# Kernel tuning notes

Hardware: AMD Instinct MI355X
Metric: run time of the kernel (lower is better)

Reference implementation:

```python
"""One layer of a hybrid decoder trunk with parallel head groups (Hymba-style).

Per layer (pre-RMSNorm everywhere, plain residual adds):
  x = x + 0.5 * SwiGLU_1(RMSNorm(x))                       # macaron half-step FFN (before mixing)
  h = RMSNorm(x)
  [attn_q|attn_k|attn_v|m_q|m_k|m_v|m_o|m_i|m_f] = h @ W_in  # ONE combined input projection
  y_A = differential attention (4 heads, NoPE, causal, 128-query blocks)
  y_B = mLSTM matrix memory (4 heads, causal conv on q/k, exp input gate,
        sigmoid forget gate, max stabiliser, chunkwise-parallel scan)
  x = x + concat(y_A, y_B) @ W_out                         # ONE output projection
  x = x + 0.5 * SwiGLU_2(RMSNorm(x))                       # macaron half-step FFN (after mixing)
out = RMSNorm_final(x)

Inputs: x (BATCH, SEQ, D_MODEL) float32 plus per-layer parameters stacked on a
leading DEPTH axis. Output: (BATCH, SEQ, D_MODEL).
"""
import math
import jax, jax.numpy as jnp
from jax import lax
import numpy as np

D_MODEL = 2048
BATCH = 1
SEQ = 16384
DEPTH = 1

D_MIX = D_MODEL
A_HEADS = 4
A_HEAD_DIM = 128
A_VDIM = 2 * A_HEAD_DIM
A_WIDTH = A_HEADS * A_VDIM
Q_BLOCK = 128
M_HEADS = 4
M_QK_DIM = 128
M_VDIM = 256
M_WIDTH = M_HEADS * M_VDIM
M_CHUNK = 128
CONV_K = 4
GATE_CAP = 15.0
D_FF = 256 * ((8 * D_MODEL // 3 + 255) // 256)
EPS = 1e-6

SPLIT_SIZES = [
    A_HEADS * 2 * A_HEAD_DIM,
    A_HEADS * 2 * A_HEAD_DIM,
    A_WIDTH,
    M_HEADS * M_QK_DIM,
    M_HEADS * M_QK_DIM,
    M_WIDTH,
    M_WIDTH,
    M_HEADS,
    M_HEADS,
]
N_IN = sum(SPLIT_SIZES)


def rmsnorm(x, g):
    x32 = x.astype(jnp.float32)
    y = x32 * lax.rsqrt(jnp.mean(x32 * x32, axis=-1, keepdims=True) + EPS)
    return (y * g.astype(jnp.float32)).astype(x.dtype)


def swiglu(h, w_gate, w_up, w_down):
    return (jax.nn.silu(h @ w_gate) * (h @ w_up)) @ w_down


def diff_attention(q, k, v, lam, head_gain, lam_init):
    B, S = q.shape[0], q.shape[1]
    nb = S // Q_BLOCK
    q = q * (A_HEAD_DIM ** -0.5)
    qb = q.reshape(B, nb, Q_BLOCK, A_HEADS, 2, A_HEAD_DIM).transpose(1, 0, 2, 3, 4, 5)
    kpos = jnp.arange(S)

    def block(args):
        qi, i = args
        s = jnp.einsum('bqhcd,bkhcd->bhcqk', qi, k).astype(jnp.float32)
        qpos = i * Q_BLOCK + jnp.arange(Q_BLOCK)
        mask = kpos[None, :] <= qpos[:, None]
        a = jax.nn.softmax(jnp.where(mask, s, -jnp.inf), axis=-1)
        w = a[:, :, 0] - lam * a[:, :, 1]
        return jnp.einsum('bhqk,bkhe->bqhe', w.astype(v.dtype), v)

    o = lax.map(block, (qb, jnp.arange(nb)))
    o = o.transpose(1, 0, 2, 3, 4).reshape(B, S, A_HEADS, A_VDIM)
    o = rmsnorm(o, head_gain) * (1.0 - lam_init)
    return o.reshape(B, S, A_WIDTH)


def causal_dwconv(x, w, b):
    y = lax.conv_general_dilated(
        x, w.astype(x.dtype), window_strides=(1,), padding=[(CONV_K - 1, 0)],
        dimension_numbers=('NWC', 'WIO', 'NWC'), feature_group_count=x.shape[-1])
    return y + b.astype(x.dtype)


def mlstm_chunkwise(q, k, v, i_pre, f_pre):
    B, S = q.shape[0], q.shape[1]
    nc = S // M_CHUNK
    L = M_CHUNK
    q = q.astype(jnp.float32) * (M_QK_DIM ** -0.5)
    k = k.astype(jnp.float32)
    v = v.astype(jnp.float32)

    def to_chunks(t):
        return t.reshape(B, nc, L, M_HEADS, t.shape[-1]).transpose(1, 0, 3, 2, 4)

    def gate_chunks(t):
        return t.reshape(B, nc, L, M_HEADS).transpose(1, 0, 3, 2)

    log_f = jax.nn.log_sigmoid(f_pre)
    xs = (to_chunks(q), to_chunks(k), to_chunks(v), gate_chunks(i_pre), gate_chunks(log_f))
    tri = jnp.tril(jnp.ones((L, L), dtype=bool))

    def step(carry, inp):
        C, n, m = carry
        qc, kc, vc, ig, lf = inp
        b = jnp.cumsum(lf, axis=-1)
        d_log = b[..., :, None] - b[..., None, :] + ig[..., None, :]
        d_log = jnp.where(tri, d_log, -jnp.inf)
        inter = b + m[..., None]
        m_t = jnp.maximum(inter, jnp.max(d_log, axis=-1))
        s_w = jnp.einsum('bhtd,bhsd->bhts', qc, kc) * jnp.exp(d_log - m_t[..., None])
        g = jnp.exp(inter - m_t)
        num = g[..., None] * jnp.einsum('bhtd,bhde->bhte', qc, C) + jnp.einsum('bhts,bhse->bhte', s_w, vc)
        den = g * jnp.einsum('bhtd,bhd->bht', qc, n) + jnp.sum(s_w, axis=-1)
        den = jnp.maximum(jnp.abs(den), jnp.exp(-m_t))
        h = num / den[..., None]
        b_last = b[..., -1]
        w_log = b_last[..., None] - b + ig
        m_new = jnp.maximum(b_last + m, jnp.max(w_log, axis=-1))
        ws = jnp.exp(w_log - m_new[..., None])
        g_state = jnp.exp(b_last + m - m_new)
        C_new = g_state[..., None, None] * C + jnp.einsum('bhs,bhsd,bhse->bhde', ws, kc, vc)
        n_new = g_state[..., None] * n + jnp.einsum('bhs,bhsd->bhd', ws, kc)
        return (C_new, n_new, m_new), h

    init = (jnp.zeros((B, M_HEADS, M_QK_DIM, M_VDIM), jnp.float32),
            jnp.zeros((B, M_HEADS, M_QK_DIM), jnp.float32),
            jnp.zeros((B, M_HEADS), jnp.float32))
    _, h = lax.scan(step, init, xs)
    return h.transpose(1, 0, 3, 2, 4).reshape(B, S, M_HEADS, M_VDIM)


def setup_inputs(seed: int = 0) -> dict:
    key = jax.random.key(seed)
    ks = jax.random.split(key, 24)
    f32 = jnp.float32

    def nrm(k, shape, scale):
        return jax.random.normal(k, shape, f32) * scale

    def gain(k, shape):
        return 1.0 + 0.02 * jax.random.normal(k, shape, f32)

    f_bias = jnp.linspace(3.0, 6.0, M_HEADS, dtype=f32)[None, :] + nrm(ks[13], (DEPTH, M_HEADS), 0.1)
    return {
        'x': nrm(ks[0], (BATCH, SEQ, D_MODEL), 1.0),
        'ffn1_norm': gain(ks[1], (DEPTH, D_MODEL)),
        'ffn1_w_gate': nrm(ks[2], (DEPTH, D_MODEL, D_FF), D_MODEL ** -0.5),
        'ffn1_w_up': nrm(ks[3], (DEPTH, D_MODEL, D_FF), D_MODEL ** -0.5),
        'ffn1_w_down': nrm(ks[4], (DEPTH, D_FF, D_MODEL), D_FF ** -0.5),
        'mix_norm': gain(ks[5], (DEPTH, D_MODEL)),
        'w_in': nrm(ks[6], (DEPTH, D_MODEL, N_IN), D_MODEL ** -0.5),
        'lam_q1': nrm(ks[7], (DEPTH, A_HEAD_DIM), 0.1),
        'lam_k1': nrm(ks[8], (DEPTH, A_HEAD_DIM), 0.1),
        'lam_q2': nrm(ks[9], (DEPTH, A_HEAD_DIM), 0.1),
        'lam_k2': nrm(ks[10], (DEPTH, A_HEAD_DIM), 0.1),
        'attn_head_norm': gain(ks[11], (DEPTH, A_HEADS, A_VDIM)),
        'conv_w': nrm(ks[12], (DEPTH, CONV_K, 1, 2 * M_HEADS * M_QK_DIM), CONV_K ** -0.5),
        'conv_b': nrm(ks[14], (DEPTH, 2 * M_HEADS * M_QK_DIM), 0.01),
        'b_igate': nrm(ks[15], (DEPTH, M_HEADS), 0.1),
        'b_fgate': f_bias,
        'mlstm_head_norm': gain(ks[16], (DEPTH, M_HEADS, M_VDIM)),
        'w_out': nrm(ks[17], (DEPTH, D_MIX, D_MODEL), D_MIX ** -0.5),
        'ffn2_norm': gain(ks[18], (DEPTH, D_MODEL)),
        'ffn2_w_gate': nrm(ks[19], (DEPTH, D_MODEL, D_FF), D_MODEL ** -0.5),
        'ffn2_w_up': nrm(ks[20], (DEPTH, D_MODEL, D_FF), D_MODEL ** -0.5),
        'ffn2_w_down': nrm(ks[21], (DEPTH, D_FF, D_MODEL), D_FF ** -0.5),
        'final_norm': gain(ks[22], (D_MODEL,)),
    }


def reference(x, ffn1_norm, ffn1_w_gate, ffn1_w_up, ffn1_w_down, mix_norm, w_in,
              lam_q1, lam_k1, lam_q2, lam_k2, attn_head_norm, conv_w, conv_b,
              b_igate, b_fgate, mlstm_head_norm, w_out, ffn2_norm, ffn2_w_gate,
              ffn2_w_up, ffn2_w_down, final_norm):
    B, S, _ = x.shape
    split_idx = list(np.cumsum(SPLIT_SIZES)[:-1])
    for l in range(DEPTH):
        x = x + 0.5 * swiglu(rmsnorm(x, ffn1_norm[l]), ffn1_w_gate[l], ffn1_w_up[l], ffn1_w_down[l])

        h = rmsnorm(x, mix_norm[l])
        a_q, a_k, a_v, m_q, m_k, m_v, m_o, m_i, m_f = jnp.split(h @ w_in[l], split_idx, axis=-1)

        lam_init = 0.8 - 0.6 * math.exp(-0.3 * l)
        lam = (jnp.exp(jnp.sum(lam_q1[l].astype(jnp.float32) * lam_k1[l].astype(jnp.float32)))
               - jnp.exp(jnp.sum(lam_q2[l].astype(jnp.float32) * lam_k2[l].astype(jnp.float32)))
               + lam_init)
        y_a = diff_attention(
            a_q.reshape(B, S, A_HEADS, 2, A_HEAD_DIM),
            a_k.reshape(B, S, A_HEADS, 2, A_HEAD_DIM),
            a_v.reshape(B, S, A_HEADS, A_VDIM),
            lam, attn_head_norm[l], lam_init)

        qk = jax.nn.silu(causal_dwconv(jnp.concatenate([m_q, m_k], axis=-1), conv_w[l], conv_b[l]))
        mq, mk = jnp.split(qk, 2, axis=-1)
        i_pre = m_i.astype(jnp.float32) + b_igate[l].astype(jnp.float32)
        f_pre = m_f.astype(jnp.float32) + b_fgate[l].astype(jnp.float32)
        i_pre = GATE_CAP * jnp.tanh(i_pre / GATE_CAP)
        f_pre = GATE_CAP * jnp.tanh(f_pre / GATE_CAP)
        hm = mlstm_chunkwise(
            mq.reshape(B, S, M_HEADS, M_QK_DIM),
            mk.reshape(B, S, M_HEADS, M_QK_DIM),
            m_v.reshape(B, S, M_HEADS, M_VDIM),
            i_pre, f_pre)
        hm = rmsnorm(hm, mlstm_head_norm[l]).reshape(B, S, M_WIDTH).astype(x.dtype)
        y_b = hm * jax.nn.sigmoid(m_o)

        x = x + jnp.concatenate([y_a, y_b], axis=-1) @ w_out[l]

        x = x + 0.5 * swiglu(rmsnorm(x, ffn2_norm[l]), ffn2_w_gate[l], ffn2_w_up[l], ffn2_w_down[l])
    return rmsnorm(x, final_norm)
```

## Files before the change

### kernel.hip

```cpp
#include <hip/hip_runtime.h>
#include <hip/hip_bf16.h>
#include <hip/hip_cooperative_groups.h>
#include <cstdio>
#include <cstdint>
namespace cg = cooperative_groups;

#ifndef MK_SPLIT
#define MK_SPLIT 0
#endif

namespace pg8 {
#define PG8_LAS __attribute__((address_space(3)))
typedef unsigned short bf16_t;
typedef short bf16x8 __attribute__((ext_vector_type(8)));
typedef float f32x4 __attribute__((ext_vector_type(4)));
typedef unsigned u32x4 __attribute__((ext_vector_type(4)));
constexpr int BM = 256, BK = 64, HALF = 128, HTB = HALF * BK * 2  , STAGE_BYTES = 8 * HTB, NXCD = 8, WGM = 8;

__host__ __device__ __forceinline__ int lds_byte(int r, int c) { const int st = (r >> 4) * 2 + (c >> 5), rr = r & 15, cc = c & 31, ob = rr * 64 + cc * 2; return st * 1024 + (ob ^ (((ob >> 9) & 1) << 5)); }
__host__ __device__ __forceinline__ void stage_rc(int b, int& R, int& C) { const int st = b / 1024, sb = b % 1024, swz = sb ^ (((sb >> 9) & 1) << 5); R = (st >> 1) * 16 + swz / 64; C = (st & 1) * 32 + (swz % 64) / 2; }
__host__ __device__ __forceinline__ int perm32(int rho) { const int n = rho >> 4, i = rho & 15; return 8 * (i >> 2) + 4 * n + (i & 3); }

struct Unit { int pm, pn; };
struct Gemm { const bf16_t* A; const bf16_t* Bt; int M, N, K; };
// ... 437 lines not shown
__device__ __forceinline__ void attn2_block(const A2Ref& c, char* lds, const int mk_wave) {
    const int lane = (int)(__builtin_amdgcn_mbcnt_hi(~0u, __builtin_amdgcn_mbcnt_lo(~0u, 0u)) & 63u), wid = mk_wave & 7, tid = wid * 64 + lane, r32 = lane & 31, hi = lane >> 5, rg = wid & 3, vh = wid >> 2;
    char* V_lds = lds + A2_V; char* K_lds = lds + A2_K; char* X = lds + A2_X + rg * A2_XS;
    float* XA = (float*)(X + 4096); float* XM = XA + 32; float* XL = XA + 64;
    const int NT = (c.P0 + 127) / 64 + 1;
    const int qlo = c.P0 + rg * 32, qm = qlo + r32 - 4 * hi;
    const int sr = tid >> 4, sc = (tid & 15) * 8, vst0 = v_st(sr, sc), vst1 = v_st(32 + sr, sc), kws = KSWZ(sr, sc * 2);
    const int vb0 = (int)(uintptr_t)V_lds + vh * SHM_V + v_rd_base(lane);
    bf16x8 qr[8];
#pragma unroll
    for (int d0 = 0; d0 < 8; ++d0) qr[d0] = load8<bf16>(c.Q + (size_t)(rg * 32 + r32) * 128 + d0 * 16 + hi * 8);
    float m_reg = -1e30f, l_reg = 0.f; f32x16 o[4] = {};
    bf16x8 sk0, sk1, sa0, sa1, sb0, sb1;
#define A2_LOAD(kb) do { const size_t ro_ = (size_t)((kb) + sr) * 128 + sc; sk0 = load8<bf16>(c.K + ro_); sk1 = load8<bf16>(c.K + ro_ + 32 * 128); \
        sa0 = load8<bf16>(c.V0 + ro_); sa1 = load8<bf16>(c.V0 + ro_ + 32 * 128); sb0 = load8<bf16>(c.V1 + ro_); sb1 = load8<bf16>(c.V1 + ro_ + 32 * 128); } while (0)
#define A2_WRITE(buf) do { *(bf16x8*)(K_lds + (buf) * SHM_K + kws) = sk0; *(bf16x8*)(K_lds + (buf) * SHM_K + kws + 32 * 256) = sk1; \
        *(bf16x8*)(V_lds + (buf) * 2 * SHM_V + vst0) = sa0; *(bf16x8*)(V_lds + (buf) * 2 * SHM_V + vst1) = sa1; \
        *(bf16x8*)(V_lds + (buf) * 2 * SHM_V + SHM_V + vst0) = sb0; *(bf16x8*)(V_lds + (buf) * 2 * SHM_V + SHM_V + vst1) = sb1; } while (0)
#define A2_VMW() asm volatile("s_waitcnt vmcnt(0)" ::: "memory")
#define A2_STEP(t, B) do { const bool more_ = (t) + 1 < NT; if (more_) A2_LOAD(((t) + 1) * 64); \
        bf16x8 pa0, pa1, pa2, pa3; \
        if (vh == (B)) { f32x16 p0, p1; float mn, alpha; \
            qkt<(B), false>(p0, p1, K_lds, r32, hi, qr, true); \
            if (64 * (t) + 63 > qlo) mask_tile(p0, p1, qm - 64 * (t), 16384u); \
            partialSM(p0, p1, m_reg, mn, alpha); finishSM(p0, p1, alpha, l_reg, pa0, pa1, pa2, pa3); \
            *(bf16x8*)(X + lane * 16) = pa0; *(bf16x8*)(X + 1024 + lane * 16) = pa1; *(bf16x8*)(X + 2048 + lane * 16) = pa2; *(bf16x8*)(X + 3072 + lane * 16) = pa3; \
            if (hi == 0) { XA[r32] = alpha; XM[r32] = m_reg; XL[r32] = l_reg; } } \
        __syncthreads(); \
        if (vh != (B)) { pa0 = *(const bf16x8*)(X + lane * 16); pa1 = *(const bf16x8*)(X + 1024 + lane * 16); pa2 = *(const bf16x8*)(X + 2048 + lane * 16); pa3 = *(const bf16x8*)(X + 3072 + lane * 16); \
            m_reg = XM[r32]; l_reg = XL[r32]; } \
        { const float a_ = XA[r32]; if (__any(a_ < 1.f)) { \
            _Pragma("unroll") for (int d_ = 0; d_ < 4; ++d_) _Pragma("unroll") for (int r = 0; r < 16; ++r) o[d_][r] *= XA[crow(r, hi)]; } } \
        pv_tile<2 * (B), false>(o, vb0, pa0, pa1, pa2, pa3, true); \
        if (more_) { A2_VMW(); A2_WRITE((B) ^ 1); } \
        __syncthreads(); } while (0)
    A2_LOAD(0); A2_VMW(); A2_WRITE(0); __syncthreads();
    for (int t = 0; t < NT; t += 2) { A2_STEP(t, 0); A2_STEP(t + 1, 1); }
    float rli[16];
#pragma unroll
    for (int r = 0; r < 16; ++r) rli[r] = __builtin_amdgcn_rcpf(XL[crow(r, hi)]);
    bf16* Ow = c.O + (size_t)(rg * 32) * LDO + vh * 128;
#pragma unroll
    for (int r = 0; r < 16; ++r) { const int orow = crow(r, hi);
#pragma unroll
        for (int d0 = 0; d0 < 4; ++d0) { const float v = o[d0][r] * rli[r]; const float vn = __shfl_xor(v, 1);
            if ((r32 & 1) == 0) *(unsigned*)(Ow + (size_t)orow * LDO + d0 * 32 + r32) = cvtpk(v, vn); } }
    __syncthreads();
#undef A2_LOAD
#undef A2_WRITE
#undef A2_VMW
#undef A2_STEP
}

constexpr int A3_XS = 4096 + 2 * 384;
constexpr int A3_LDS = A2_X + 4 * A3_XS;
__device__ __forceinline__ void attn3_block(const A2Ref& c, char* lds, const int mk_wave) {
    int lane_ = (int)(__builtin_amdgcn_mbcnt_hi(~0u, __builtin_amdgcn_mbcnt_lo(~0u, 0u)) & 63u); asm volatile("" : "+v"(lane_));
    const int lane = lane_ & 63, wid = mk_wave & 7, tid = wid * 64 + lane, r32 = lane & 31, hi = lane >> 5, rg = wid & 3, vh = wid >> 2;
    char* V_lds = lds + A2_V; char* K_lds = lds + A2_K; char* X = lds + A2_X + rg * A3_XS;
    float* XS = (float*)(X + 4096);
    const int NT = (c.P0 + 127) / 64 + 1;
    const int qlo = c.P0 + rg * 32, qm = qlo + r32 - 4 * hi;
    const int sr = tid >> 4, sc = (tid & 15) * 8, vst0 = v_st(sr, sc), vst1 = v_st(32 + sr, sc), kws = KSWZ(sr, sc * 2);
    const int vb0 = (int)(uintptr_t)V_lds + vh * SHM_V + v_rd_base(lane);
    bf16x8 qr[8];
#pragma unroll
    for (int d0 = 0; d0 < 8; ++d0) qr[d0] = load8<bf16>(c.Q + (size_t)(rg * 32 + r32) * 128 + d0 * 16 + hi * 8);
    float m_reg = -1e30f, l_reg = 0.f; f32x16 o[4] = {};
    bf16x8 sk0, sk1, sa0, sa1, sb0, sb1, pa0, pa1, pa2, pa3;
    const unsigned so = (unsigned)(sr * 128 + sc) * 2u;
#define A3_G(base, kb, rows) (*(const bf16x8*)((const char*)((base) + (size_t)((kb) + (rows)) * 128) + so))
#define A3_LOADK(kb) do { sk0 = A3_G(c.K, kb, 0); sk1 = A3_G(c.K, kb, 32); } while (0)
#define A3_LOADV(kb) do { sa0 = A3_G(c.V0, kb, 0); sa1 = A3_G(c.V0, kb, 32); sb0 = A3_G(c.V1, kb, 0); sb1 = A3_G(c.V1, kb, 32); } while (0)
#define A3_WRITEK(buf) do { *(bf16x8*)(K_lds + (buf) * SHM_K + kws) = sk0; *(bf16x8*)(K_lds + (buf) * SHM_K + kws + 32 * 256) = sk1; } while (0)
#define A3_WRITEV(buf) do { *(bf16x8*)(V_lds + (buf) * 2 * SHM_V + vst0) = sa0; *(bf16x8*)(V_lds + (buf) * 2 * SHM_V + vst1) = sa1; \
        *(bf16x8*)(V_lds + (buf) * 2 * SHM_V + SHM_V + vst0) = sb0; *(bf16x8*)(V_lds + (buf) * 2 * SHM_V + SHM_V + vst1) = sb1; } while (0)
#define A3_VMW() asm volatile("s_waitcnt vmcnt(0)" ::: "memory")
#define A3_SOFTMAX_PUBLISH(T, PS) do { float mn_, alpha_; \
        if (64 * (T) + 63 > qlo) mask_tile(p0, p1, qm - 64 * (T), 16384u); \
        partialSM(p0, p1, m_reg, mn_, alpha_); finishSM(p0, p1, alpha_, l_reg, pa0, pa1, pa2, pa3); \
        *(bf16x8*)(X + lane * 16) = pa0; *(bf16x8*)(X + 1024 + lane * 16) = pa1; *(bf16x8*)(X + 2048 + lane * 16) = pa2; *(bf16x8*)(X + 3072 + lane * 16) = pa3; \
        if (hi == 0) { XS[(PS) * 96 + r32] = alpha_; XS[(PS) * 96 + 32 + r32] = m_reg; XS[(PS) * 96 + 64 + r32] = l_reg; } } while (0)
    A3_LOADK(0); A3_LOADV(0); A3_VMW(); A3_WRITEK(0); A3_WRITEV(0); A3_LOADK(64); A3_VMW(); A3_WRITEK(1);
    __syncthreads();
    if (vh == 0) { f32x16 p0, p1; qkt<0, false>(p0, p1, K_lds, r32, hi, qr, true); A3_SOFTMAX_PUBLISH(0, 0); }
    __syncthreads();
#define A3_STEP(t, B) do { const bool more1_ = (t) + 1 < NT, more2_ = (t) + 2 < NT; \
        f32x16 p0, p1; \
        if (vh != (B) && more1_) { qkt<(B) ^ 1, false>(p0, p1, K_lds, r32, hi, qr, true); } \
        SBAR(); \
        if (more2_) A3_LOADK(((t) + 2) * 64); if (more1_) A3_LOADV(((t) + 1) * 64); \
        if (vh != (B)) { pa0 = *(const bf16x8*)(X + lane * 16); pa1 = *(const bf16x8*)(X + 1024 + lane * 16); pa2 = *(const bf16x8*)(X + 2048 + lane * 16); pa3 = *(const bf16x8*)(X + 3072 + lane * 16); \
            m_reg = XS[(B) * 96 + 32 + r32]; l_reg = XS[(B) * 96 + 64 + r32]; } \
        { const float a_ = XS[(B) * 96 + r32]; if (__any(a_ < 1.f)) { \
            _Pragma("unroll") for (int d_ = 0; d_ < 4; ++d_) _Pragma("unroll") for (int r = 0; r < 16; ++r) o[d_][r] *= XS[(B) * 96 + crow(r, hi)]; } } \
        pv_tile<2 * (B), false>(o, vb0, pa0, pa1, pa2, pa3, true); \
        SBAR(); \
        if (vh != (B) && more1_) A3_SOFTMAX_PUBLISH((t) + 1, (B) ^ 1); \
        if (more1_) { A3_VMW(); if (more2_) A3_WRITEK(B); A3_WRITEV((B) ^ 1); } \
        __syncthreads(); } while (0)
    for (int t = 0; t < NT; t += 2) { A3_STEP(t, 0); A3_STEP(t + 1, 1); }
    float rli[16];
#pragma unroll
    for (int r = 0; r < 16; ++r) rli[r] = __builtin_amdgcn_rcpf(XS[96 + 64 + crow(r, hi)]);
    bf16* Ow = c.O + (size_t)(rg * 32) * LDO + vh * 128;
#pragma unroll
    for (int r = 0; r < 16; ++r) { const int orow = crow(r, hi);
#pragma unroll
        for (int d0 = 0; d0 < 4; ++d0) { const float v = o[d0][r] * rli[r]; const float vn = __shfl_xor(v, 1);
            if ((r32 & 1) == 0) *(unsigned*)(Ow + (size_t)orow * LDO + d0 * 32 + r32) = cvtpk(v, vn); } }
    __syncthreads();
#undef A3_G
#undef A3_LOADK
#undef A3_LOADV
#undef A3_WRITEK
#undef A3_WRITEV
#undef A3_VMW
#undef A3_SOFTMAX_PUBLISH
#undef A3_STEP
}

}

constexpr int S_ = 16384, DM = 2048, FF = 5632, NIN = 6152, NINP = 6144, PLD = 3072;
constexpr int NWAVES = 8, NTHR = 512;
constexpr int C_MQ = 0, C_MK = 512, C_MV = 1024, C_MO = 2048;
constexpr size_t MiB = 1u << 20, KiB = 1u << 10;
constexpr size_t WS_ROWSS1 = 0, WS_ROWSS2 = 64 * KiB, WS_SC = 192 * KiB  , WS_DN = 256 * KiB, WS_GATES = 512 * KiB;
constexpr size_t WS_BAR = 128 * KiB;
constexpr size_t WS_WGU = 1 * MiB, WS_WD = 45 * MiB, WS_WIN = 67 * MiB, WS_WOUT = 92 * MiB;
constexpr size_t WS_XN = 100 * MiB;
constexpr size_t WS_BIG = 164 * MiB;
constexpr size_t WS_Y = 356 * MiB;
constexpr size_t WS_CT = 420 * MiB;
constexpr size_t WS_QC = 452 * MiB, WS_KC = 468 * MiB;
constexpr size_t WS_NST = 484 * MiB;
constexpr size_t WS_GW = 484 * MiB + 512 * KiB;
constexpr size_t WS_END = 485 * MiB;
constexpr int LDS_BYTES = 147456;

#define LAS __attribute__((address_space(3)))
typedef unsigned short bfu;
typedef unsigned v4u __attribute__((ext_vector_type(4)));
typedef unsigned v2u __attribute__((ext_vector_type(2)));
typedef float f32x4 __attribute__((ext_vector_type(4)));
typedef short bf16x8 __attribute__((ext_vector_type(8)));
#define MFMA16(a, b, c) __builtin_amdgcn_mfma_f32_16x16x32_bf16(a, b, c, 0, 0, 0)
#define LDS_WAIT() asm volatile("s_waitcnt lgkmcnt(0)" ::: "memory")
__device__ __forceinline__ unsigned f2bf(float f) { unsigned u = __builtin_bit_cast(unsigned, f); return (u + 0x7fffu + ((u >> 16) & 1u)) >> 16; }
__device__ __forceinline__ unsigned pk2(float lo, float hi) { return f2bf(lo) | (f2bf(hi) << 16); }
__device__ __forceinline__ float bf2f(unsigned b) { return __builtin_bit_cast(float, b << 16); }
__device__ __forceinline__ int mk_lane() { return (int)(__builtin_amdgcn_mbcnt_hi(~0u, __builtin_amdgcn_mbcnt_lo(~0u, 0u)) & 63u); }
__device__ __forceinline__ float wave_sum(float v) {
#pragma unroll
    for (int o = 1; o < 64; o <<= 1) v += __shfl_xor(v, o);
    return v;
}
__device__ __forceinline__ float silu(float x) { return x / (1.0f + __expf(-x)); }

__device__ __forceinline__ void cvt_item(const float* __restrict__ W, int ldw, int ncols, const float* __restrict__ gain, bfu* WT, int K, int dst_row0, int k0, int n0, LAS float* scr, int lane) {
    const int nq = (lane & 15) * 4, kr = lane >> 4, n = n0 + nq;
#pragma unroll 8
    for (int i = 0; i < 16; ++i) { const int kk = 4 * i + kr; f32x4 v = (f32x4){0.f, 0.f, 0.f, 0.f};
        if (n < ncols) v = *(const f32x4*)(W + (size_t)(k0 + kk) * ldw + n);
        if (gain) v = v * gain[k0 + kk];
        LAS float* d = scr + kk * 65 + nq; d[0] = v[0]; d[1] = v[1]; d[2] = v[2]; d[3] = v[3]; }
    LDS_WAIT(); asm volatile("" ::: "memory");
    const int c = lane & 7;
#pragma unroll
    for (int j = 0; j < 8; ++j) { const int nn = (lane >> 3) + 8 * j; const LAS float* s = scr + (8 * c) * 65 + nn;
        v4u o; o.x = pk2(s[0 * 65], s[1 * 65]); o.y = pk2(s[2 * 65], s[3 * 65]); o.z = pk2(s[4 * 65], s[5 * 65]); o.w = pk2(s[6 * 65], s[7 * 65]);
        *(v4u*)(WT + (size_t)(dst_row0 + nn) * K + k0 + 8 * c) = o; }
    LDS_WAIT(); asm volatile("" ::: "memory");
}
// ... 276 lines not shown
#pragma unroll
    for (int nt = 0; nt < 16; ++nt)
#pragma unroll
        for (int j = 0; j < 4; ++j) HS[(16 * wid + 4 * fq + j) * 260 + 16 * nt + fr] = num[nt][j] * ssq[j];
    __syncthreads();
    for (int task = tid; task < 4096; task += NTHR) {
        const int r = task >> 5, c8 = (task & 31) * 8; const size_t row = (size_t)(row0 + r);
        const f32x4 h0 = *(const LAS f32x4*)(HS + r * 260 + c8), h1 = *(const LAS f32x4*)(HS + r * 260 + c8 + 4);
        const f32x4 g0 = *(const f32x4*)(hgain + h * 256 + c8), g1 = *(const f32x4*)(hgain + h * 256 + c8 + 4);
        const v4u mo = *(const v4u*)(PROJ + row * PLD + C_MO + h * 256 + c8);
        v4u o;
        o.x = pk2(h0[0] * g0[0] / (1.0f + __expf(-bf2f(mo.x & 0xffffu))), h0[1] * g0[1] / (1.0f + __expf(-bf2f(mo.x >> 16))));
        o.y = pk2(h0[2] * g0[2] / (1.0f + __expf(-bf2f(mo.y & 0xffffu))), h0[3] * g0[3] / (1.0f + __expf(-bf2f(mo.y >> 16))));
        o.z = pk2(h1[0] * g1[0] / (1.0f + __expf(-bf2f(mo.z & 0xffffu))), h1[1] * g1[1] / (1.0f + __expf(-bf2f(mo.z >> 16))));
        o.w = pk2(h1[2] * g1[2] / (1.0f + __expf(-bf2f(mo.w & 0xffffu))), h1[3] * g1[3] / (1.0f + __expf(-bf2f(mo.w >> 16))));
        *(v4u*)(Y + row * DM + 1024 + h * 256 + c8) = o;
    }
    __syncthreads();
}

__device__ __forceinline__ att::BlockRef<att::bf16, att::bf16> att_ref(int i, int pass, const bfu* PROJ, bfu* OATT) {
    int ph, x;
    if (gridDim.x == 256) { ph = ((i >> 8) & 1) * 8 + (blockIdx.x & 7); x = blockIdx.x >> 3; }
    else { ph = (i >> 5) & 15; x = i & 31; }
    const int qb = pass ? 63 - x : x, h = ph >> 2, c = (ph >> 1) & 1, vh = ph & 1;
    att::BlockRef<att::bf16, att::bf16> r;
    constexpr size_t MSZ = (size_t)16384 * 128;
    r.Q = (const att::bf16*)(PROJ + (size_t)(2 * h + c) * MSZ + (size_t)qb * 256 * 128);
    r.K = (const att::bf16*)(PROJ + (size_t)(8 + 2 * h + c) * MSZ);
    r.V = (const att::bf16*)(PROJ + (size_t)(16 + 2 * h + vh) * MSZ);
    r.O = (att::bf16*)(OATT + (size_t)qb * 256 * 2048 + h * 512 + c * 256 + vh * 128);
    r.P0 = qb * 256;
    return r;
}
__device__ __forceinline__ void attn_phase(char* lds, const bfu* PROJ, bfu* OATT, const int TOTAL, const int mk_wave) {
    using namespace att;
    int i = blockIdx.x; if (i >= TOTAL) return;
    int pass = 0;
    BlockRef<bf16, bf16> cur = att_ref(i, 0, PROJ, OATT);
    Seam<bf16> S;
    causal_swa_prime<bf16, bf16>(cur, S_, lds, S, mk_wave);
    for (;;) {
        const bool more_pass = pass == 0, more_item = i + (int)gridDim.x < TOTAL, last = !more_pass && !more_item;
        int in_ = i, passn = pass + 1;
        if (!more_pass) { passn = 0; in_ = more_item ? i + (int)gridDim.x : i; }
        const BlockRef<bf16, bf16> nxt = last ? cur : att_ref(in_, passn, PROJ, OATT);
        causal_swa_block<bf16, bf16>(cur, nxt, S_, S_, lds, S, mk_wave);
        if (last) break;
        cur = nxt; i = in_; pass = passn;
    }
}

#ifndef ATTN2
#define ATTN2 2
#endif
__device__ __forceinline__ att::A2Ref att2_ref(int i, int pass, const bfu* PROJ, bfu* OATT) {
    int hc, x;
    if (gridDim.x == 256) { hc = blockIdx.x & 7; x = ((i >> 8) & 1) * 32 + (blockIdx.x >> 3); }
    else { hc = (i >> 6) & 7; x = i & 63; }
    const int qb = pass ? 127 - x : x, h = hc >> 1, c = hc & 1;
    constexpr size_t MSZ = (size_t)16384 * 128;
    att::A2Ref r;
    r.Q = (const att::bf16*)(PROJ + (size_t)(2 * h + c) * MSZ + (size_t)qb * 128 * 128);
    r.K = (const att::bf16*)(PROJ + (size_t)(8 + 2 * h + c) * MSZ);
    r.V0 = (const att::bf16*)(PROJ + (size_t)(16 + 2 * h) * MSZ); r.V1 = (const att::bf16*)(PROJ + (size_t)(16 + 2 * h + 1) * MSZ);
    r.O = (att::bf16*)(OATT + (size_t)qb * 128 * 2048 + h * 512 + c * 256);
    r.P0 = qb * 128;
    return r;
}
__device__ __forceinline__ void attn2_phase(char* lds, const bfu* PROJ, bfu* OATT, const int TOTAL, const int mk_wave) {
    for (int i = blockIdx.x; i < TOTAL; i += gridDim.x)
        for (int pass = 0; pass < 2; ++pass) { const att::A2Ref r = att2_ref(i, pass, PROJ, OATT); if (ATTN2 == 2) att::attn3_block(r, lds, mk_wave); else att::attn2_block(r, lds, mk_wave); }
}

__global__ void __launch_bounds__(NTHR, 2) mega_fwd(Args args) {
    extern __shared__ __attribute__((aligned(16))) unsigned char lds_raw[];
    LAS unsigned char* lds = (LAS unsigned char*)lds_raw;
    const int wave = __builtin_amdgcn_readfirstlane((int)threadIdx.x >> 6);
    const int G = gridDim.x, gw = blockIdx.x * NWAVES + wave, NGW = G * NWAVES;
#define AS4 __attribute__((address_space(4)))
#define PH_BEGIN int koff_ = 0; asm volatile("" : "+s"(koff_)); const AS4 char* kp_ = (const AS4 char*)__builtin_amdgcn_kernarg_segment_ptr() + koff_; \
    unsigned char* ws = *(unsigned char* const AS4*)(kp_ + 192); float* out = *(float* const AS4*)(kp_ + 184); (void)out; (void)ws; const int lane = mk_lane(), tid = wave * 64 + lane; (void)tid; (void)lane;
#define KIN(i) (*(const float* const AS4*)(kp_ + 8 * (i)))
#define Wgu ((bfu*)(ws + WS_WGU))
#define Wd ((bfu*)(ws + WS_WD))
#define Win ((bfu*)(ws + WS_WIN))
#define Wout ((bfu*)(ws + WS_WOUT))
#define XN ((bfu*)(ws + WS_XN))
#define BIG ((bfu*)(ws + WS_BIG))
#define Y ((bfu*)(ws + WS_Y))
#define CT ((bfu*)(ws + WS_CT))
#define QC ((bfu*)(ws + WS_QC))
#define KC ((bfu*)(ws + WS_KC))
#define NST ((float*)(ws + WS_NST))
#define rowss1 ((float*)(ws + WS_ROWSS1))
#define rowss2 ((float*)(ws + WS_ROWSS2))
#define SC ((float*)(ws + WS_SC))
#define DN ((float*)(ws + WS_DN))
#define GATES ((float*)(ws + WS_GATES))
#define DELTA ((float*)(ws + WS_XN))
#define OATT ((bfu*)(ws + WS_XN))
#define PROJM (BIG + (size_t)24 * 16384 * 128)
    const int lo = args.ph_lo, hi = args.ph_hi;
    if (hi - lo > 1) {
        if (wave == 0 && mk_lane() == 0) { volatile LAS unsigned* st = (volatile LAS unsigned*)(lds + LDS_BYTES - 64); st[0] = 0u; st[1] = 0u;
            (void)xb_add(&((unsigned*)(args.ws + WS_BAR))[XB_XCNT(xb_xcc_id())], 1u); }
        __syncthreads();
    }
#ifndef PHMASK
#define PHMASK 0xfff
#endif
#define IN(k) (((PHMASK >> (k)) & 1) && lo <= (k) && (k) < hi)
#ifndef PROBE_MASK
#define PROBE_MASK 0
#endif
#define NREP(k) (((PROBE_MASK >> (k)) & 1) ? 2 : 1)
#define STAGGER_DELAY(N) do { const int sn_ = (int)((blockIdx.x >> 3) & 3) * (N); for (int sd_ = 0; sd_ < sn_; ++sd_) __builtin_amdgcn_s_sleep(85); } while (0)
#define SYNC(k) do { if (IN(k) && IN((k) + 1)) { if (lo < 0) cg::this_grid().sync();     \
        { int kb_ = 0; asm volatile("" : "+s"(kb_)); unsigned char* wsb_ = *(unsigned char* const AS4*)((const AS4 char*)__builtin_amdgcn_kernarg_segment_ptr() + kb_ + 192); \
               xcd_barrier((unsigned*)(wsb_ + WS_BAR), (volatile LAS unsigned*)(lds + LDS_BYTES - 64), wave == 0 && mk_lane() == 0); \
               if ((PROBE_MASK >> 14) & 1) xcd_barrier((unsigned*)(wsb_ + WS_BAR), (volatile LAS unsigned*)(lds + LDS_BYTES - 64), wave == 0 && mk_lane() == 0); } } } while (0)

    if (IN(0)) for (int rep_ = 0; rep_ < NREP(0); ++rep_) { PH_BEGIN
        const float* x = KIN(0);
        LAS float* scr = (LAS float*)(lds + wave * 16640);
// ... 146 lines not shown
```

Baseline: 4.175 ms.

## Add attn4 block variant with register-staged K/V prefetch and split softmax

Adds a new attention block kernel, attn4_block, and makes it the default through ATTN2=3. It prefetches the next K/V tile into registers while computing the current one, and it splits the 64 key columns across two wave groups that exchange row maxima and probabilities through LDS. It also uses a lazy rescale threshold to skip alpha updates and packs P with permlane32_swap. The extra __syncthreads per step and the higher register pressure could offset the overlap gains.

Measured after the change: 4.101 ms. About the same (-1.8%).

```diff
diff --git a/kernel.hip b/kernel.hip
--- a/kernel.hip
+++ b/kernel.hip
@@ -581,6 +581,89 @@
 #undef A3_STEP
 }
 
+constexpr int A4_XS = 4096 + 512;
+constexpr int A4_AL = A2_X + 4 * A4_XS;
+constexpr int A4_LDS = A4_AL + 8 * 128;
+__device__ __forceinline__ void attn4_block(const A2Ref& c, char* lds, const int mk_wave) {
+    int lane_ = (int)(__builtin_amdgcn_mbcnt_hi(~0u, __builtin_amdgcn_mbcnt_lo(~0u, 0u)) & 63u); asm volatile("" : "+v"(lane_));
+    const int lane = lane_ & 63, wid = mk_wave & 7, tid = wid * 64 + lane, r32 = lane & 31, hi = lane >> 5, rg = wid & 3, vh = wid >> 2;
+    char* V_lds = lds + A2_V; char* K_lds = lds + A2_K; char* X = lds + A2_X + rg * A4_XS;
+    float* XM = (float*)(X + 4096); float* XL = XM + 64; float* AL = (float*)(lds + A4_AL + wid * 128);
+    const int NT = (c.P0 + 127) / 64 + 1;
+    const int qlo = c.P0 + rg * 32, qm = qlo + r32 - 4 * hi;
+    const int sr = tid >> 4, sc = (tid & 15) * 8, vst0 = v_st(sr, sc), vst1 = v_st(32 + sr, sc), kws = KSWZ(sr, sc * 2);
+    const unsigned so = (unsigned)(sr * 128 + sc) * 2u;
+    const int vb0 = (int)(uintptr_t)V_lds + vh * SHM_V + v_rd_base(lane);
+    bf16x8 qr[8];
+#pragma unroll
+    for (int d0 = 0; d0 < 8; ++d0) qr[d0] = load8<bf16>(c.Q + (size_t)(rg * 32 + r32) * 128 + d0 * 16 + hi * 8);
+    float m_reg = -1e30f, l_reg = 0.f; f32x16 o[4] = {};
+    bf16x8 sk0, sk1, sa0, sa1, sb0, sb1;
+    constexpr float C2 = 1.4426950408889634f * SCALE;
+#define A4_G(base, kb, rows) (*(const bf16x8*)((const char*)((base) + (size_t)((kb) + (rows)) * 128) + so))
+#define A4_LOAD(kb) do { sk0 = A4_G(c.K, kb, 0); sk1 = A4_G(c.K, kb, 32); sa0 = A4_G(c.V0, kb, 0); sa1 = A4_G(c.V0, kb, 32); sb0 = A4_G(c.V1, kb, 0); sb1 = A4_G(c.V1, kb, 32); } while (0)
+#define A4_WRITE(buf) do { *(bf16x8*)(K_lds + (buf) * SHM_K + kws) = sk0; *(bf16x8*)(K_lds + (buf) * SHM_K + kws + 32 * 256) = sk1; \
+        *(bf16x8*)(V_lds + (buf) * 2 * SHM_V + vst0) = sa0; *(bf16x8*)(V_lds + (buf) * 2 * SHM_V + vst1) = sa1; \
+        *(bf16x8*)(V_lds + (buf) * 2 * SHM_V + SHM_V + vst0) = sb0; *(bf16x8*)(V_lds + (buf) * 2 * SHM_V + SHM_V + vst1) = sb1; } while (0)
+#define A4_VMW() asm volatile("s_waitcnt vmcnt(0)" ::: "memory")
+#define A4_PK(P, B_, OUT) do { unsigned a0_ = cvtpk(P[B_+0], P[B_+1]), a1_ = cvtpk(P[B_+2], P[B_+3]), b0_ = cvtpk(P[B_+4], P[B_+5]), b1_ = cvtpk(P[B_+6], P[B_+7]); \
+        auto r0_ = __builtin_amdgcn_permlane32_swap(a0_, b0_, false, false); auto r1_ = __builtin_amdgcn_permlane32_swap(a1_, b1_, false, false); \
+        u32x4 w_ = {r0_[0], r1_[0], r0_[1], r1_[1]}; OUT = *reinterpret_cast<bf16x8*>(&w_); } while (0)
+    A4_LOAD(0); A4_VMW(); A4_WRITE(0); A4_LOAD(64);
+    __syncthreads();
+#define A4_STEP(t, B) do { \
+        f32x16 p = f32x16{}; \
+        { const char* kb_[4]; \
+          _Pragma("unroll") for (int dd = 0; dd < 4; ++dd) kb_[dd] = K_lds + (B) * SHM_K + vh * (32 * 256) + KSWZ(r32, (dd * 16 + hi * 8) * 2); \
+          _Pragma("unroll") for (int d0 = 0; d0 < 8; ++d0) { const bf16x8 b_ = *reinterpret_cast<const bf16x8*>(kb_[d0 & 3] + (d0 >> 2) * 128); p = __builtin_amdgcn_mfma_f32_32x32x16_bf16(b_, qr[d0], p, 0, 0, 0); } } \
+        if (64 * (t) + 32 * vh + 31 > qlo) { const int dq_ = qm - 64 * (t) - 32 * vh; \
+            _Pragma("unroll") for (int r = 0; r < 16; ++r) { const int cc_ = (r & 3) + 8 * (r >> 2); if ((unsigned)(dq_ - cc_) >= 16384u) p[r] = -__builtin_inff(); } } \
+        float pmax_ = p[0]; \
+        _Pragma("unroll") for (int r = 1; r < 16; ++r) pmax_ = fmaxf(pmax_, p[r]); \
+        { auto rr_ = __builtin_amdgcn_permlane32_swap(__float_as_uint(pmax_), __float_as_uint(pmax_), false, false); pmax_ = fmaxf(__uint_as_float(rr_[0]), __uint_as_float(rr_[1])); } \
+        if (hi == 0) XM[vh * 32 + r32] = pmax_; \
+        __syncthreads(); \
+        if ((t) + 1 < NT) { A4_VMW(); A4_WRITE((B) ^ 1); if ((t) + 2 < NT) A4_LOAD(((t) + 2) * 64); } \
+        pmax_ = fmaxf(pmax_, XM[(vh ^ 1) * 32 + r32]); \
+        float mn_, alpha_; \
+        if (__builtin_expect(__all((pmax_ - m_reg) * SCALE <= THR), 1)) { mn_ = m_reg; alpha_ = 1.f; } \
+        else { mn_ = fmaxf(m_reg, pmax_); alpha_ = __builtin_amdgcn_exp2f((m_reg - mn_) * C2); m_reg = mn_; } \
+        { const float mnL_ = -mn_ * C2; float ps_ = 0.f; \
+          _Pragma("unroll") for (int r = 0; r < 16; ++r) { p[r] = __builtin_amdgcn_exp2f(fmaf(p[r], C2, mnL_)); ps_ += p[r]; } \
+          auto rr_ = __builtin_amdgcn_permlane32_swap(__float_as_uint(ps_), __float_as_uint(ps_), false, false); ps_ = __uint_as_float(rr_[0]) + __uint_as_float(rr_[1]); \
+          l_reg = l_reg * alpha_ + ps_; } \
+        bf16x8 pa0, pa1, pa2, pa3, pm0_, pm1_; \
+        A4_PK(p, 0, pm0_); A4_PK(p, 8, pm1_); \
+        *(bf16x8*)(X + vh * 2048 + lane * 16) = pm0_; *(bf16x8*)(X + vh * 2048 + 1024 + lane * 16) = pm1_; \
+        if (hi == 0) AL[r32] = alpha_; \
+        __syncthreads(); \
+        { const bf16x8 po0_ = *(const bf16x8*)(X + (vh ^ 1) * 2048 + lane * 16), po1_ = *(const bf16x8*)(X + (vh ^ 1) * 2048 + 1024 + lane * 16); \
+          if (vh == 0) { pa0 = pm0_; pa1 = pm1_; pa2 = po0_; pa3 = po1_; } else { pa0 = po0_; pa1 = po1_; pa2 = pm0_; pa3 = pm1_; } } \
+        if (__any(alpha_ < 1.f)) { \
+            _Pragma("unroll") for (int d_ = 0; d_ < 4; ++d_) _Pragma("unroll") for (int r = 0; r < 16; ++r) o[d_][r] *= AL[crow(r, hi)]; } \
+        pv_tile<2 * (B), false>(o, vb0, pa0, pa1, pa2, pa3, true); \
+    } while (0)
+    for (int t = 0; t < NT; t += 2) { A4_STEP(t, 0); A4_STEP(t + 1, 1); }
+    if (hi == 0) XL[vh * 32 + r32] = l_reg;
+    __syncthreads();
+    float rli[16];
+#pragma unroll
+    for (int r = 0; r < 16; ++r) rli[r] = __builtin_amdgcn_rcpf(XL[crow(r, hi)] + XL[32 + crow(r, hi)]);
+    bf16* Ow = c.O + (size_t)(rg * 32) * LDO + vh * 128;
+#pragma unroll
+    for (int r = 0; r < 16; ++r) { const int orow = crow(r, hi);
+#pragma unroll
+        for (int d0 = 0; d0 < 4; ++d0) { const float v = o[d0][r] * rli[r]; const float vn = __shfl_xor(v, 1);
+            if ((r32 & 1) == 0) *(unsigned*)(Ow + (size_t)orow * LDO + d0 * 32 + r32) = cvtpk(v, vn); } }
+    __syncthreads();
+#undef A4_G
+#undef A4_LOAD
+#undef A4_WRITE
+#undef A4_VMW
+#undef A4_PK
+#undef A4_STEP
+}
+
 }
 
 constexpr int S_ = 16384, DM = 2048, FF = 5632, NIN = 6152, NINP = 6144, PLD = 3072;
@@ -963,7 +1046,7 @@
 }
 
 #ifndef ATTN2
-#define ATTN2 2
+#define ATTN2 3
 #endif
 __device__ __forceinline__ att::A2Ref att2_ref(int i, int pass, const bfu* PROJ, bfu* OATT) {
     int hc, x;
@@ -981,7 +1064,7 @@
 }
 __device__ __forceinline__ void attn2_phase(char* lds, const bfu* PROJ, bfu* OATT, const int TOTAL, const int mk_wave) {
     for (int i = blockIdx.x; i < TOTAL; i += gridDim.x)
-        for (int pass = 0; pass < 2; ++pass) { const att::A2Ref r = att2_ref(i, pass, PROJ, OATT); if (ATTN2 == 2) att::attn3_block(r, lds, mk_wave); else att::attn2_block(r, lds, mk_wave); }
+        for (int pass = 0; pass < 2; ++pass) { const att::A2Ref r = att2_ref(i, pass, PROJ, OATT); if (ATTN2 == 3) att::attn4_block(r, lds, mk_wave); else if (ATTN2 == 2) att::attn3_block(r, lds, mk_wave); else att::attn2_block(r, lds, mk_wave); }
 }
 
 __global__ void __launch_bounds__(NTHR, 2) mega_fwd(Args args) {
```

## Split attention QK across both wave halves with per-half softmax and lazy rescale

Applied to the files above, without the earlier changes.

Replaces the attn3 attention block with attn6. Instead of one half of the waves computing QK^T and softmax for the next tile while the other does PV, each wave half now computes a 32-key slice of QK^T and publishes its partial max and packed probabilities through LDS. Softmax uses a thresholded lazy max update, packs probabilities with permlane32_swap, and keeps separate row sums per half that are combined at the end. The aim is to balance MFMA work across all waves and cut barriers per tile. The cost is more LDS space and extra cross-half exchange.

Result: faster. 3.944 ms (-5.5%).

```diff
diff --git a/kernel.hip b/kernel.hip
--- a/kernel.hip
+++ b/kernel.hip
@@ -513,57 +513,104 @@
 #undef A2_STEP
 }
 
-constexpr int A3_XS = 4096 + 2 * 384;
-constexpr int A3_LDS = A2_X + 4 * A3_XS;
-__device__ __forceinline__ void attn3_block(const A2Ref& c, char* lds, const int mk_wave) {
+constexpr int A6_XS = 8192 + 1024;
+constexpr int A6_LDS = A2_X + 4 * A6_XS + 8 * 128;
+__device__ __forceinline__ void attn6_block(const A2Ref& c, char* lds, const int mk_wave) {
     int lane_ = (int)(__builtin_amdgcn_mbcnt_hi(~0u, __builtin_amdgcn_mbcnt_lo(~0u, 0u)) & 63u); asm volatile("" : "+v"(lane_));
     const int lane = lane_ & 63, wid = mk_wave & 7, tid = wid * 64 + lane, r32 = lane & 31, hi = lane >> 5, rg = wid & 3, vh = wid >> 2;
-    char* V_lds = lds + A2_V; char* K_lds = lds + A2_K; char* X = lds + A2_X + rg * A3_XS;
-    float* XS = (float*)(X + 4096);
+    char* V_lds = lds + A2_V; char* K_lds = lds + A2_K; char* X = lds + A2_X + rg * A6_XS;
+    float* XM = (float*)(X + 8192); float* XL = XM + 128; float* AL = (float*)(lds + A2_X + 4 * A6_XS + wid * 128);
     const int NT = (c.P0 + 127) / 64 + 1;
     const int qlo = c.P0 + rg * 32, qm = qlo + r32 - 4 * hi;
     const int sr = tid >> 4, sc = (tid & 15) * 8, vst0 = v_st(sr, sc), vst1 = v_st(32 + sr, sc), kws = KSWZ(sr, sc * 2);
+    const unsigned so = (unsigned)(sr * 128 + sc) * 2u;
     const int vb0 = (int)(uintptr_t)V_lds + vh * SHM_V + v_rd_base(lane);
     bf16x8 qr[8];
 #pragma unroll
     for (int d0 = 0; d0 < 8; ++d0) qr[d0] = load8<bf16>(c.Q + (size_t)(rg * 32 + r32) * 128 + d0 * 16 + hi * 8);
     float m_reg = -1e30f, l_reg = 0.f; f32x16 o[4] = {};
-    bf16x8 sk0, sk1, sa0, sa1, sb0, sb1, pa0, pa1, pa2, pa3;
-    const unsigned so = (unsigned)(sr * 128 + sc) * 2u;
-#define A3_G(base, kb, rows) (*(const bf16x8*)((const char*)((base) + (size_t)((kb) + (rows)) * 128) + so))
-#define A3_LOADK(kb) do { sk0 = A3_G(c.K, kb, 0); sk1 = A3_G(c.K, kb, 32); } while (0)
-#define A3_LOADV(kb) do { sa0 = A3_G(c.V0, kb, 0); sa1 = A3_G(c.V0, kb, 32); sb0 = A3_G(c.V1, kb, 0); sb1 = A3_G(c.V1, kb, 32); } while (0)
-#define A3_WRITEK(buf) do { *(bf16x8*)(K_lds + (buf) * SHM_K + kws) = sk0; *(bf16x8*)(K_lds + (buf) * SHM_K + kws + 32 * 256) = sk1; } while (0)
-#define A3_WRITEV(buf) do { *(bf16x8*)(V_lds + (buf) * 2 * SHM_V + vst0) = sa0; *(bf16x8*)(V_lds + (buf) * 2 * SHM_V + vst1) = sa1; \
+    bf16x8 sk0, sk1, sa0, sa1, sb0, sb1;
+    constexpr float C2 = 1.4426950408889634f * SCALE;
+#define A4_G(base, kb, rows) (*(const bf16x8*)((const char*)((base) + (size_t)((kb) + (rows)) * 128) + so))
+#define A4_LOAD(kb) do { sk0 = A4_G(c.K, kb, 0); sk1 = A4_G(c.K, kb, 32); sa0 = A4_G(c.V0, kb, 0); sa1 = A4_G(c.V0, kb, 32); sb0 = A4_G(c.V1, kb, 0); sb1 = A4_G(c.V1, kb, 32); } while (0)
+#define A4_WRITE(buf) do { *(bf16x8*)(K_lds + (buf) * SHM_K + kws) = sk0; *(bf16x8*)(K_lds + (buf) * SHM_K + kws + 32 * 256) = sk1; \
+        *(bf16x8*)(V_lds + (buf) * 2 * SHM_V + vst0) = sa0; *(bf16x8*)(V_lds + (buf) * 2 * SHM_V + vst1) = sa1; \
         *(bf16x8*)(V_lds + (buf) * 2 * SHM_V + SHM_V + vst0) = sb0; *(bf16x8*)(V_lds + (buf) * 2 * SHM_V + SHM_V + vst1) = sb1; } while (0)
-#define A3_VMW() asm volatile("s_waitcnt vmcnt(0)" ::: "memory")
-#define A3_SOFTMAX_PUBLISH(T, PS) do { float mn_, alpha_; \
-        if (64 * (T) + 63 > qlo) mask_tile(p0, p1, qm - 64 * (T), 16384u); \
-        partialSM(p0, p1, m_reg, mn_, alpha_); finishSM(p0, p1, alpha_, l_reg, pa0, pa1, pa2, pa3); \
-        *(bf16x8*)(X + lane * 16) = pa0; *(bf16x8*)(X + 1024 + lane * 16) = pa1; *(bf16x8*)(X + 2048 + lane * 16) = pa2; *(bf16x8*)(X + 3072 + lane * 16) = pa3; \
-        if (hi == 0) { XS[(PS) * 96 + r32] = alpha_; XS[(PS) * 96 + 32 + r32] = m_reg; XS[(PS) * 96 + 64 + r32] = l_reg; } } while (0)
-    A3_LOADK(0); A3_LOADV(0); A3_VMW(); A3_WRITEK(0); A3_WRITEV(0); A3_LOADK(64); A3_VMW(); A3_WRITEK(1);
-    __syncthreads();
-    if (vh == 0) { f32x16 p0, p1; qkt<0, false>(p0, p1, K_lds, r32, hi, qr, true); A3_SOFTMAX_PUBLISH(0, 0); }
-    __syncthreads();
-#define A3_STEP(t, B) do { const bool more1_ = (t) + 1 < NT, more2_ = (t) + 2 < NT; \
-        f32x16 p0, p1; \
-        if (vh != (B) && more1_) { qkt<(B) ^ 1, false>(p0, p1, K_lds, r32, hi, qr, true); } \
-        SBAR(); \
-        if (more2_) A3_LOADK(((t) + 2) * 64); if (more1_) A3_LOADV(((t) + 1) * 64); \
-        if (vh != (B)) { pa0 = *(const bf16x8*)(X + lane * 16); pa1 = *(const bf16x8*)(X + 1024 + lane * 16); pa2 = *(const bf16x8*)(X + 2048 + lane * 16); pa3 = *(const bf16x8*)(X + 3072 + lane * 16); \
-            m_reg = XS[(B) * 96 + 32 + r32]; l_reg = XS[(B) * 96 + 64 + r32]; } \
-        { const float a_ = XS[(B) * 96 + r32]; if (__any(a_ < 1.f)) { \
-            _Pragma("unroll") for (int d_ = 0; d_ < 4; ++d_) _Pragma("unroll") for (int r = 0; r < 16; ++r) o[d_][r] *= XS[(B) * 96 + crow(r, hi)]; } } \
+#define A6_LOADK(kb) do { sk0 = A4_G(c.K, kb, 0); sk1 = A4_G(c.K, kb, 32); } while (0)
+#define A6_LOADV(kb) do { sa0 = A4_G(c.V0, kb, 0); sa1 = A4_G(c.V0, kb, 32); sb0 = A4_G(c.V1, kb, 0); sb1 = A4_G(c.V1, kb, 32); } while (0)
+#define A6_WRITEK(buf) do { *(bf16x8*)(K_lds + (buf) * SHM_K + kws) = sk0; *(bf16x8*)(K_lds + (buf) * SHM_K + kws + 32 * 256) = sk1; } while (0)
+#define A6_WRITEV(buf) do { *(bf16x8*)(V_lds + (buf) * 2 * SHM_V + vst0) = sa0; *(bf16x8*)(V_lds + (buf) * 2 * SHM_V + vst1) = sa1; \
+        *(bf16x8*)(V_lds + (buf) * 2 * SHM_V + SHM_V + vst0) = sb0; *(bf16x8*)(V_lds + (buf) * 2 * SHM_V + SHM_V + vst1) = sb1; } while (0)
+#define A4_VMW() asm volatile("s_waitcnt vmcnt(0)" ::: "memory")
+#define A4_PK(P, B_, OUT) do { unsigned a0_ = cvtpk(P[B_+0], P[B_+1]), a1_ = cvtpk(P[B_+2], P[B_+3]), b0_ = cvtpk(P[B_+4], P[B_+5]), b1_ = cvtpk(P[B_+6], P[B_+7]); \
+        auto r0_ = __builtin_amdgcn_permlane32_swap(a0_, b0_, false, false); auto r1_ = __builtin_amdgcn_permlane32_swap(a1_, b1_, false, false); \
+        u32x4 w_ = {r0_[0], r1_[0], r0_[1], r1_[1]}; OUT = *reinterpret_cast<bf16x8*>(&w_); } while (0)
+#define A5_QK(T, KB) do { p = f32x16{}; \
+        { const char* kb_[4]; \
+          _Pragma("unroll") for (int dd = 0; dd < 4; ++dd) kb_[dd] = K_lds + (KB) * SHM_K + vh * (32 * 256) + KSWZ(r32, (dd * 16 + hi * 8) * 2); \
+          _Pragma("unroll") for (int d0 = 0; d0 < 8; ++d0) { const bf16x8 b_ = *reinterpret_cast<const bf16x8*>(kb_[d0 & 3] + (d0 >> 2) * 128); p = __builtin_amdgcn_mfma_f32_32x32x16_bf16(b_, qr[d0], p, 0, 0, 0); } } } while (0)
+#define A5_MAX(T) do { \
+        if (64 * (T) + 32 * vh + 31 > qlo) { const int dq_ = qm - 64 * (T) - 32 * vh; \
+            _Pragma("unroll") for (int r = 0; r < 16; ++r) { const int cc_ = (r & 3) + 8 * (r >> 2); if ((unsigned)(dq_ - cc_) >= 16384u) p[r] = -__builtin_inff(); } } \
+        pmax_ = p[0]; \
+        _Pragma("unroll") for (int r = 1; r < 16; ++r) pmax_ = fmaxf(pmax_, p[r]); \
+        { auto rr_ = __builtin_amdgcn_permlane32_swap(__float_as_uint(pmax_), __float_as_uint(pmax_), false, false); pmax_ = fmaxf(__uint_as_float(rr_[0]), __uint_as_float(rr_[1])); } \
+        if (hi == 0) XM[vh * 32 + r32] = pmax_; } while (0)
+#define A5_SOFTMAX() do { \
+        pmax_ = fmaxf(pmax_, XM[(vh ^ 1) * 32 + r32]); \
+        float mn_; \
+        if (__builtin_expect(__all((pmax_ - m_reg) * SCALE <= THR), 1)) { mn_ = m_reg; alpha_ = 1.f; } \
+        else { mn_ = fmaxf(m_reg, pmax_); alpha_ = __builtin_amdgcn_exp2f((m_reg - mn_) * C2); m_reg = mn_; } \
+        { const float mnL_ = -mn_ * C2; float ps_ = 0.f; \
+          _Pragma("unroll") for (int r = 0; r < 16; ++r) { p[r] = __builtin_amdgcn_exp2f(fmaf(p[r], C2, mnL_)); ps_ += p[r]; } \
+          auto rr_ = __builtin_amdgcn_permlane32_swap(__float_as_uint(ps_), __float_as_uint(ps_), false, false); ps_ = __uint_as_float(rr_[0]) + __uint_as_float(rr_[1]); \
+          l_reg = l_reg * alpha_ + ps_; } \
+        A4_PK(p, 0, pm0_); A4_PK(p, 8, pm1_); \
+        *(bf16x8*)(X + vh * 2048 + lane * 16) = pm0_; *(bf16x8*)(X + vh * 2048 + 1024 + lane * 16) = pm1_; \
+        if (hi == 0) AL[r32] = alpha_; } while (0)
+    f32x16 p; float pmax_, alpha_ = 1.f; bf16x8 pm0_, pm1_;
+    A4_LOAD(0); A4_VMW(); A4_WRITE(0); A6_LOADK(64); A4_VMW(); A6_WRITEK(1); A6_LOADV(64); if (2 < NT) A6_LOADK(128);
+    __syncthreads();
+    A5_QK(0, 0); A5_MAX(0);
+    __syncthreads();
+    A5_SOFTMAX();
+    __syncthreads();
+#define A6_STEP(t, B) do { \
+        bf16x8 pa0, pa1, pa2, pa3; \
+        { const bf16x8 po0_ = *(const bf16x8*)(X + (B) * 4096 + (vh ^ 1) * 2048 + lane * 16), po1_ = *(const bf16x8*)(X + (B) * 4096 + (vh ^ 1) * 2048 + 1024 + lane * 16); \
+          if (vh == 0) { pa0 = pm0_; pa1 = pm1_; pa2 = po0_; pa3 = po1_; } else { pa0 = po0_; pa1 = po1_; pa2 = pm0_; pa3 = pm1_; } } \
+        const float cand_ = fmaxf(pmax_, XM[(B) * 64 + (vh ^ 1) * 32 + r32]);                         \
+        const bool more1_ = (t) + 1 < NT; \
+        if (more1_) { A4_VMW(); A6_WRITEV((B) ^ 1); if ((t) + 2 < NT) A6_LOADV(((t) + 2) * 64); }     \
+        if (more1_) A5_QK((t) + 1, (B) ^ 1); \
         pv_tile<2 * (B), false>(o, vb0, pa0, pa1, pa2, pa3, true); \
-        SBAR(); \
-        if (vh != (B) && more1_) A3_SOFTMAX_PUBLISH((t) + 1, (B) ^ 1); \
-        if (more1_) { A3_VMW(); if (more2_) A3_WRITEK(B); A3_WRITEV((B) ^ 1); } \
-        __syncthreads(); } while (0)
-    for (int t = 0; t < NT; t += 2) { A3_STEP(t, 0); A3_STEP(t + 1, 1); }
+        if (!__all((cand_ - m_reg) * SCALE <= THR)) {                                      \
+            const float mn_ = fmaxf(m_reg, cand_), al_ = __builtin_amdgcn_exp2f((m_reg - mn_) * C2); m_reg = mn_; l_reg *= al_; \
+            if (hi == 0) AL[r32] = al_; asm volatile("s_waitcnt lgkmcnt(0)" ::: "memory"); \
+            _Pragma("unroll") for (int d_ = 0; d_ < 4; ++d_) _Pragma("unroll") for (int r = 0; r < 16; ++r) o[d_][r] *= AL[crow(r, hi)]; } \
+        if (more1_) { \
+            if (64 * ((t) + 1) + 32 * vh + 31 > qlo) { const int dq_ = qm - 64 * ((t) + 1) - 32 * vh; \
+                _Pragma("unroll") for (int r = 0; r < 16; ++r) { const int cc_ = (r & 3) + 8 * (r >> 2); if ((unsigned)(dq_ - cc_) >= 16384u) p[r] = -__builtin_inff(); } } \
+            pmax_ = p[0]; \
+            _Pragma("unroll") for (int r = 1; r < 16; ++r) pmax_ = fmaxf(pmax_, p[r]); \
+            { auto rr_ = __builtin_amdgcn_permlane32_swap(__float_as_uint(pmax_), __float_as_uint(pmax_), false, false); pmax_ = fmaxf(__uint_as_float(rr_[0]), __uint_as_float(rr_[1])); } \
+            { const float mnL_ = -m_reg * C2; float ps_ = 0.f; \
+              _Pragma("unroll") for (int r = 0; r < 16; ++r) { p[r] = __builtin_amdgcn_exp2f(fmaf(p[r], C2, mnL_)); ps_ += p[r]; } \
+              auto rr_ = __builtin_amdgcn_permlane32_swap(__float_as_uint(ps_), __float_as_uint(ps_), false, false); ps_ = __uint_as_float(rr_[0]) + __uint_as_float(rr_[1]); \
+              l_reg += ps_; } \
+            A4_PK(p, 0, pm0_); A4_PK(p, 8, pm1_); \
+            *(bf16x8*)(X + ((B) ^ 1) * 4096 + vh * 2048 + lane * 16) = pm0_; *(bf16x8*)(X + ((B) ^ 1) * 4096 + vh * 2048 + 1024 + lane * 16) = pm1_; \
+            if (hi == 0) XM[((B) ^ 1) * 64 + vh * 32 + r32] = pmax_; \
+            if ((t) + 2 < NT) { A6_WRITEK(B); if ((t) + 3 < NT) A6_LOADK(((t) + 3) * 64); }     \
+            __syncthreads(); } \
+    } while (0)
+    for (int t = 0; t < NT; t += 2) { A6_STEP(t, 0); A6_STEP(t + 1, 1); }
+    __syncthreads();
+    if (hi == 0) XL[vh * 32 + r32] = l_reg;
+    __syncthreads();
     float rli[16];
 #pragma unroll
-    for (int r = 0; r < 16; ++r) rli[r] = __builtin_amdgcn_rcpf(XS[96 + 64 + crow(r, hi)]);
+    for (int r = 0; r < 16; ++r) rli[r] = __builtin_amdgcn_rcpf(XL[crow(r, hi)] + XL[32 + crow(r, hi)]);
     bf16* Ow = c.O + (size_t)(rg * 32) * LDO + vh * 128;
 #pragma unroll
     for (int r = 0; r < 16; ++r) { const int orow = crow(r, hi);
@@ -571,14 +618,19 @@
         for (int d0 = 0; d0 < 4; ++d0) { const float v = o[d0][r] * rli[r]; const float vn = __shfl_xor(v, 1);
             if ((r32 & 1) == 0) *(unsigned*)(Ow + (size_t)orow * LDO + d0 * 32 + r32) = cvtpk(v, vn); } }
     __syncthreads();
-#undef A3_G
-#undef A3_LOADK
-#undef A3_LOADV
-#undef A3_WRITEK
-#undef A3_WRITEV
-#undef A3_VMW
-#undef A3_SOFTMAX_PUBLISH
-#undef A3_STEP
+#undef A4_G
+#undef A4_LOAD
+#undef A4_WRITE
+#undef A4_VMW
+#undef A4_PK
+#undef A5_QK
+#undef A5_MAX
+#undef A5_SOFTMAX
+#undef A6_STEP
+#undef A6_WRITEK
+#undef A6_LOADK
+#undef A6_LOADV
+#undef A6_WRITEV
 }
 
 }
@@ -963,7 +1015,7 @@
 }
 
 #ifndef ATTN2
-#define ATTN2 2
+#define ATTN2 5
 #endif
 __device__ __forceinline__ att::A2Ref att2_ref(int i, int pass, const bfu* PROJ, bfu* OATT) {
     int hc, x;
@@ -981,7 +1033,7 @@
 }
 __device__ __forceinline__ void attn2_phase(char* lds, const bfu* PROJ, bfu* OATT, const int TOTAL, const int mk_wave) {
     for (int i = blockIdx.x; i < TOTAL; i += gridDim.x)
-        for (int pass = 0; pass < 2; ++pass) { const att::A2Ref r = att2_ref(i, pass, PROJ, OATT); if (ATTN2 == 2) att::attn3_block(r, lds, mk_wave); else att::attn2_block(r, lds, mk_wave); }
+        for (int pass = 0; pass < 2; ++pass) { const att::A2Ref r = att2_ref(i, pass, PROJ, OATT); att::attn6_block(r, lds, mk_wave); }
 }
 
 __global__ void __launch_bounds__(NTHR, 2) mega_fwd(Args args) {
```
